# Performance work log

Measured on AMD Instinct MI355X. Metric: run time of the kernel, lower is better.

The kernel has to match this reference:

```python
"""Two-layer interleaved hybrid decoder trunk (post-norm, DeepNorm residual scaling).

Layer i uses token mixer (i mod 2): layer 0 = multi-head latent attention (MLA, DeepSeek-V3 style,
low-rank compressed q / kv latents plus a decoupled rotary key shared across heads), layer 1 =
MoBA block-sparse attention (256-position key blocks, per-query top-3 fully-past blocks chosen by
q . mean(k_block), plus the query's own block with a causal mask, keys/values gathered). Every
mixer is followed by a dense SwiGLU FFN. Each sub-layer: x <- LayerNorm(alpha * x + f(x)).

Inputs:  x (BATCH, SEQ, D_MODEL) float32 plus per-layer stacked weights.
Output:  (BATCH, SEQ, D_MODEL).
"""
import jax, jax.numpy as jnp
from jax import lax

D_MODEL = 1024
BATCH = 1
SEQ = 16384
DEPTH = 2

N_MIXERS = 2
ROPE_THETA = 500000.0
Q_BLOCK = 128
NEG_INF = -1e30
LN_EPS = 1e-5
RMS_EPS = 1e-6
MLA_HEADS = 8
MLA_Q_RANK = 384
MLA_KV_RANK = 256
MLA_NOPE_DIM = 128
MLA_ROPE_DIM = 64
MLA_V_DIM = 128
MLA_QK_DIM = MLA_NOPE_DIM + MLA_ROPE_DIM
MOBA_HEADS = 8
MOBA_HEAD_DIM = D_MODEL // MOBA_HEADS
MOBA_ROT_DIM = MOBA_HEAD_DIM // 4
MOBA_BLOCK = 256
MOBA_TOPK = 3
MOBA_Q_CHUNK = 32
D_FF = -(-(8 * D_MODEL) // (3 * 256)) * 256
DEEPNORM_ALPHA = (2 * DEPTH) ** 0.25
DEEPNORM_BETA = (8 * DEPTH) ** -0.25
N_MLA_LAYERS = (DEPTH + 1) // 2
N_MOBA_LAYERS = DEPTH // 2


def layer_norm(x, g, b):
    xf = x.astype(jnp.float32)
    mu = xf.mean(-1, keepdims=True)
    var = jnp.square(xf - mu).mean(-1, keepdims=True)
    return ((xf - mu) * lax.rsqrt(var + LN_EPS) * g + b).astype(x.dtype)


def rms_norm(x, g):
    xf = x.astype(jnp.float32)
    return (xf * lax.rsqrt(jnp.square(xf).mean(-1, keepdims=True) + RMS_EPS) * g).astype(x.dtype)


def rotary_tables(seq_len, rot_dim):
    inv_freq = ROPE_THETA ** (-jnp.arange(0, rot_dim, 2, dtype=jnp.float32) / rot_dim)
    ang = jnp.arange(seq_len, dtype=jnp.float32)[:, None] * inv_freq[None, :]
    return jnp.cos(ang), jnp.sin(ang)


def apply_rope(x, cos, sin):
    x1, x2 = jnp.split(x, 2, axis=-1)
    out = jnp.concatenate([x1 * cos - x2 * sin, x2 * cos + x1 * sin], axis=-1)
    return out.astype(x.dtype)


def partial_rope(x, cos, sin):
    return jnp.concatenate([apply_rope(x[..., :MOBA_ROT_DIM], cos, sin), x[..., MOBA_ROT_DIM:]], axis=-1)


def mla_mixer(x, cos, sin, w_dqkv, q_norm, w_uq, kv_norm, w_ukv, w_o):
    B, S, _ = x.shape
    H = MLA_HEADS
    lat = x @ w_dqkv
    c_q, c_kv, k_rope = jnp.split(lat, [MLA_Q_RANK, MLA_Q_RANK + MLA_KV_RANK], axis=-1)
    q = (rms_norm(c_q, q_norm) @ w_uq).reshape(B, S, H, MLA_QK_DIM).transpose(0, 2, 1, 3)
    q_nope = q[..., :MLA_NOPE_DIM]
    q_rope = apply_rope(q[..., MLA_NOPE_DIM:], cos, sin)
    k_rope = apply_rope(k_rope, cos, sin)
    kv = (rms_norm(c_kv, kv_norm) @ w_ukv).reshape(B, S, H, MLA_NOPE_DIM + MLA_V_DIM).transpose(0, 2, 1, 3)
    k_nope, v = kv[..., :MLA_NOPE_DIM], kv[..., MLA_NOPE_DIM:]
    scale = MLA_QK_DIM ** -0.5
    kpos = jnp.arange(S)

    def attend_block(i):
        start = i * Q_BLOCK
        qn = lax.dynamic_slice_in_dim(q_nope, start, Q_BLOCK, axis=2)
        qr = lax.dynamic_slice_in_dim(q_rope, start, Q_BLOCK, axis=2)
        s = (jnp.einsum('bhqd,bhkd->bhqk', qn, k_nope)
             + jnp.einsum('bhqr,bkr->bhqk', qr, k_rope)).astype(jnp.float32) * scale
        qpos = start + jnp.arange(Q_BLOCK)
        s = jnp.where(kpos[None, :] <= qpos[:, None], s, NEG_INF)
        p = jax.nn.softmax(s, axis=-1).astype(v.dtype)
        return jnp.einsum('bhqk,bhkv->bhqv', p, v)

    out = lax.map(attend_block, jnp.arange(S // Q_BLOCK))
    out = out.transpose(1, 0, 3, 2, 4).reshape(B, S, H * MLA_V_DIM)
    return out @ w_o


def moba_mixer(x, cos, sin, w_qkv, w_o):
    B, S, _ = x.shape
    H, Dh = MOBA_HEADS, MOBA_HEAD_DIM
    qkv = (x @ w_qkv).reshape(B, S, 3, H, Dh).transpose(2, 0, 3, 1, 4)
    q = partial_rope(qkv[0], cos, sin)
    k = partial_rope(qkv[1], cos, sin)
    v = qkv[2]
    nb = max(-(-S // MOBA_BLOCK), MOBA_TOPK)
    pad = nb * MOBA_BLOCK - S
    k_blocks = jnp.pad(k, ((0, 0), (0, 0), (0, pad), (0, 0))).reshape(B, H, nb, MOBA_BLOCK, Dh)
    v_blocks = jnp.pad(v, ((0, 0), (0, 0), (0, pad), (0, 0))).reshape(B, H, nb, MOBA_BLOCK, Dh)
    k_mean = k_blocks.astype(jnp.float32).mean(axis=3).astype(k.dtype)
    scale = Dh ** -0.5
    bi = jnp.arange(B)[:, None, None, None]
    hi = jnp.arange(H)[None, :, None, None]
    blk_ids = jnp.arange(nb)
    offs = jnp.arange(MOBA_BLOCK)
    n_sel = MOBA_TOPK * MOBA_BLOCK

    def attend_chunk(i):
        start = i * MOBA_Q_CHUNK
        qc = lax.dynamic_slice_in_dim(q, start, MOBA_Q_CHUNK, axis=2)
        qpos = start + jnp.arange(MOBA_Q_CHUNK)
        own = start // MOBA_BLOCK
        gate = jnp.einsum('bhqd,bhnd->bhqn', qc, k_mean).astype(jnp.float32)
        gate = jnp.where(blk_ids < own, gate, NEG_INF)
        _, sel = lax.top_k(gate, MOBA_TOPK)
        sel_valid = sel < own
        k_sel = k_blocks[bi, hi, sel]
        v_sel = v_blocks[bi, hi, sel]
        s_sel = jnp.einsum('bhqd,bhqnkd->bhqnk', qc, k_sel).astype(jnp.float32) * scale
        s_sel = jnp.where(sel_valid[..., None], s_sel, NEG_INF).reshape(B, H, MOBA_Q_CHUNK, n_sel)
        k_own = lax.dynamic_index_in_dim(k_blocks, own, axis=2, keepdims=False)
        v_own = lax.dynamic_index_in_dim(v_blocks, own, axis=2, keepdims=False)
        s_own = jnp.einsum('bhqd,bhkd->bhqk', qc, k_own).astype(jnp.float32) * scale
        kpos = own * MOBA_BLOCK + offs
        s_own = jnp.where(kpos[None, :] <= qpos[:, None], s_own, NEG_INF)
        p = jax.nn.softmax(jnp.concatenate([s_sel, s_own], axis=-1), axis=-1).astype(v.dtype)
        p_sel = p[..., :n_sel].reshape(B, H, MOBA_Q_CHUNK, MOBA_TOPK, MOBA_BLOCK)
        p_own = p[..., n_sel:]
        return (jnp.einsum('bhqnk,bhqnkd->bhqd', p_sel, v_sel)
                + jnp.einsum('bhqk,bhkd->bhqd', p_own, v_own))

    out = lax.map(attend_chunk, jnp.arange(S // MOBA_Q_CHUNK))
    out = out.transpose(1, 0, 3, 2, 4).reshape(B, S, H * Dh)
    return out @ w_o


def swiglu(x, w_in, w_out):
    g, u = jnp.split(x @ w_in, 2, axis=-1)
    return (jax.nn.silu(g) * u) @ w_out


def setup_inputs(seed: int = 0) -> dict:
    key = jax.random.key(seed)
    ks = jax.random.split(key, 20)
    nrm = lambda k, shape, fan_in, gain=1.0: jax.random.normal(k, shape, jnp.float32) * (fan_in ** -0.5) * gain
    gain_vec = lambda k, shape: 1.0 + 0.02 * jax.random.normal(k, shape, jnp.float32)
    Lm, Lb, L = N_MLA_LAYERS, N_MOBA_LAYERS, DEPTH
    return {
        "x": jax.random.normal(ks[0], (BATCH, SEQ, D_MODEL), jnp.float32),
        "mla_w_dqkv": nrm(ks[1], (Lm, D_MODEL, MLA_Q_RANK + MLA_KV_RANK + MLA_ROPE_DIM), D_MODEL),
        "mla_q_norm": gain_vec(ks[2], (Lm, MLA_Q_RANK)),
        "mla_w_uq": nrm(ks[3], (Lm, MLA_Q_RANK, MLA_HEADS * MLA_QK_DIM), MLA_Q_RANK),
        "mla_kv_norm": gain_vec(ks[4], (Lm, MLA_KV_RANK)),
        "mla_w_ukv": nrm(ks[5], (Lm, MLA_KV_RANK, MLA_HEADS * (MLA_NOPE_DIM + MLA_V_DIM)), MLA_KV_RANK),
        "mla_w_o": nrm(ks[6], (Lm, MLA_HEADS * MLA_V_DIM, D_MODEL), MLA_HEADS * MLA_V_DIM, DEEPNORM_BETA),
        "moba_w_qkv": nrm(ks[7], (Lb, D_MODEL, 3 * MOBA_HEADS * MOBA_HEAD_DIM), D_MODEL),
        "moba_w_o": nrm(ks[8], (Lb, MOBA_HEADS * MOBA_HEAD_DIM, D_MODEL), MOBA_HEADS * MOBA_HEAD_DIM, DEEPNORM_BETA),
        "ffn_w_in": nrm(ks[9], (L, D_MODEL, 2 * D_FF), D_MODEL),
        "ffn_w_out": nrm(ks[10], (L, D_FF, D_MODEL), D_FF, DEEPNORM_BETA),
        "ln_mix_g": gain_vec(ks[11], (L, D_MODEL)),
        "ln_mix_b": 0.02 * jax.random.normal(ks[12], (L, D_MODEL), jnp.float32),
        "ln_ffn_g": gain_vec(ks[13], (L, D_MODEL)),
        "ln_ffn_b": 0.02 * jax.random.normal(ks[14], (L, D_MODEL), jnp.float32),
    }


def reference(x, mla_w_dqkv, mla_q_norm, mla_w_uq, mla_kv_norm, mla_w_ukv, mla_w_o,
              moba_w_qkv, moba_w_o, ffn_w_in, ffn_w_out, ln_mix_g, ln_mix_b, ln_ffn_g, ln_ffn_b):
    S = x.shape[1]
    cos_mla, sin_mla = rotary_tables(S, MLA_ROPE_DIM)
    cos_moba, sin_moba = rotary_tables(S, MOBA_ROT_DIM)
    for i in range(DEPTH):
        j = i // N_MIXERS
        if i % N_MIXERS == 0:
            h = mla_mixer(x, cos_mla, sin_mla, mla_w_dqkv[j], mla_q_norm[j], mla_w_uq[j],
                          mla_kv_norm[j], mla_w_ukv[j], mla_w_o[j])
        else:
            h = moba_mixer(x, cos_moba, sin_moba, moba_w_qkv[j], moba_w_o[j])
        x = layer_norm(DEEPNORM_ALPHA * x + h, ln_mix_g[i], ln_mix_b[i])
        x = layer_norm(DEEPNORM_ALPHA * x + swiglu(x, ffn_w_in[i], ffn_w_out[i]), ln_ffn_g[i], ln_ffn_b[i])
    return x
```

## Files before the change

kernel.hip:

```cpp
#include <hip/hip_runtime.h>
#include <hip/hip_cooperative_groups.h>
#include <cstdint>
#include <cstdio>
namespace cg = cooperative_groups;

#ifndef MK_MULTI
#define MK_MULTI 0
#endif
#define PROBE_MASK 0u

#define DI __device__ __forceinline__
typedef unsigned short bf16_t;
typedef short bf16x8 __attribute__((ext_vector_type(8)));
typedef short s16x4 __attribute__((ext_vector_type(4)));
typedef float f32x4 __attribute__((ext_vector_type(4)));
typedef float f32x16 __attribute__((ext_vector_type(16)));
typedef unsigned u32x4 __attribute__((ext_vector_type(4)));
typedef unsigned u32x2 __attribute__((ext_vector_type(2)));

constexpr int S = 16384, DM = 1024, DFF = 2816;
constexpr int NTHR = 512;
constexpr size_t MiB = 1u << 20;
constexpr size_t WS_CTL = 0;
constexpr size_t WS_COSM = 1 * MiB, WS_SINM = 3 * MiB;
// ... 259 lines not shown
constexpr float QSCALE_A = 0.10411754627697264f;
constexpr float QSCALE_B = 0.12751743082459868f;
template <int KK> DI void rs_pre(const bf16_t* A, int lda, int pm) {
    float* rs = (float*)(g_lds + 131072);
    int tid = threadIdx.x; asm volatile("" : "+v"(tid));
    const int row = tid >> 1, half = tid & 1;
    const bf16_t* p = A + (size_t)(pm * BM + row) * lda + half * (KK / 2);
    float ss = 0.f;
#pragma unroll 4
    for (int i = 0; i < KK / 16; ++i) {
        const bf16x8 v = *(const bf16x8*)(p + i * 8);
#pragma unroll
        for (int j = 0; j < 8; ++j) { const float f = bf2f((unsigned short)v[j]); ss += f * f; }
    }
    ss += __shfl_xor(ss, 1);
    if (!half) rs[row] = rsqrtf(ss * (1.0f / KK) + 1e-6f);
}
struct EpiQ {
    const bf16_t* A; bf16_t* Q; const float* cosM; const float* sinM;
    DI void pre(int pm) const { rs_pre<384>(A, 640, pm); }
    DI void operator()(const f32x4 (&acc)[2][2][4][2], int pm, int pn, int wr, int wc, int fr, int fq) const {
        const float* rs = (const float*)(g_lds + 131072);
        EPI_LOOP_BEGIN
            v = v * (rs[rl] * QSCALE_A);
            const int c = col % 192;
            if (c >= 128) { const int i0 = (c - 128) >> 1; v = rope4(v, cosM + row * 32 + i0, sinM + row * 32 + i0); }
            st_bf4(Q + (size_t)row * 1536 + col, v);
        EPI_LOOP_END
    }
};
struct EpiKV {
    const bf16_t* A; bf16_t* KV;
    DI void pre(int pm) const { rs_pre<256>(A, 640, pm); }
    DI void operator()(const f32x4 (&acc)[2][2][4][2], int pm, int pn, int wr, int wc, int fr, int fq) const {
        const float* rs = (const float*)(g_lds + 131072);
        EPI_LOOP_BEGIN
            v = v * rs[rl];
            st_bf4(KV + (size_t)row * 2048 + col, v);
        EPI_LOOP_END
    }
};
struct EpiRes {
    const float* R; float* Y;
    DI void pre(int) const {}
    DI void operator()(const f32x4 (&acc)[2][2][4][2], int pm, int pn, int wr, int wc, int fr, int fq) const {
        EPI_LOOP_BEGIN
            const f32x4 r = *(const f32x4*)(R + (size_t)row * DM + col);
            *(f32x4*)(Y + (size_t)row * DM + col) = r * 1.4142135623730951f + v;
        EPI_LOOP_END
    }
};
struct EpiSwiglu {
    bf16_t* H;
    DI void pre(int) const {}
    DI void operator()(const f32x4 (&acc)[2][2][4][2], int pm, int pn, int wr, int wc, int fr, int fq) const {
#pragma unroll
        for (int ai = 0; ai < 2; ++ai)
#pragma unroll
            for (int m = 0; m < 4; ++m) {
                const int row = pm * BM + ai * HALF + wr * 64 + m * 16 + fr;
#pragma unroll
                for (int bj = 0; bj < 2; ++bj) {
                    const f32x4 g = acc[ai][bj][m][0], u = acc[ai][bj][m][1];
                    f32x4 h;
#pragma unroll
                    for (int j = 0; j < 4; ++j) h[j] = g[j] * __builtin_amdgcn_rcpf(1.0f + __builtin_amdgcn_exp2f(-1.4426950408889634f * g[j])) * u[j];
                    st_bf4(H + (size_t)row * DFF + pn * 128 + bj * 64 + wc * 16 + fq * 4, h);
                }
            }
    }
};
struct EpiMobaQKV {
    bf16_t* QKV; const float* cosB; const float* sinB;
    DI void pre(int) const {}
    DI void operator()(const f32x4 (&acc)[2][2][4][2], int pm, int pn, int wr, int wc, int fr, int fq) const {
        EPI_LOOP_BEGIN
            if (col < 2048) { const int c = col & 127; if (c < 32) { const int i0 = c >> 1; v = rope4(v, cosB + row * 16 + i0, sinB + row * 16 + i0); } }
            if (col < 1024) v = v * QSCALE_B;
            st_bf4(QKV + (size_t)row * 3072 + col, v);
        EPI_LOOP_END
    }
};

constexpr int AL_K0 = 0, AL_KB = 24576, AL_V0 = 49152, AL_VB = 16384, AL_W = 98304;
#define MFMA32(a, b, c) __builtin_amdgcn_mfma_f32_32x32x16_bf16((a), (b), (c), 0, 0, 0)
DI void dma16(const void* g, unsigned ldsoff) {
    __builtin_amdgcn_global_load_lds((const unsigned*)g, (LAS unsigned*)((LAS unsigned char*)g_lds + ldsoff), 16, 0, 0);
}
DI bf16x8 pack8(const f32x16& x, int s) {
    u32x4 w = {cvtpk(x[8 * s], x[8 * s + 1]), cvtpk(x[8 * s + 2], x[8 * s + 3]), cvtpk(x[8 * s + 4], x[8 * s + 5]), cvtpk(x[8 * s + 6], x[8 * s + 7])};
    return __builtin_bit_cast(bf16x8, w);
}
template <int ND> struct KBase { int b[ND == 12 ? 4 : 8]; };
template <int ND> DI KBase<ND> make_kbase(int r32, int hi) {
    KBase<ND> k;
    if constexpr (ND == 12) {
#pragma unroll
        for (int dd = 0; dd < 4; ++dd) k.b[dd] = r32 * 384 + (((dd * 2 + hi) ^ ((r32 >> 1) & 7)) << 4);
    } else {
#pragma unroll
        for (int dd = 0; dd < 8; ++dd) k.b[dd] = r32 * 256 + (((dd * 2 + hi) ^ (r32 & 15)) << 4);
    }
    return k;
}
DI unsigned v_lane_base(int lane) {
    const int i16 = lane & 15, g = lane >> 4, rowq = i16 >> 2, pp = i16 & 3, colblk = g & 1, hi = g >> 1;
    return (unsigned)(hi * 1024 + rowq * 64 + colblk * 32 + pp * 8);
}
template <int ND>
DI void qk_tile(int kbuf_off, const KBase<ND>& kb, const bf16x8* qr, f32x16& p0, f32x16& p1) {
    p0 = f32x16{}; p1 = f32x16{};
    constexpr int RS = (ND == 12) ? 384 : 256;
    const unsigned char* kbuf = g_lds + kbuf_off;
#pragma unroll
    for (int dg = 0; dg < ND / 2; ++dg) {
        bf16x8 b0[2], b1[2];
#pragma unroll
        for (int i = 0; i < 2; ++i) {
            const int d0 = dg * 2 + i;
            const unsigned char* a = (ND == 12) ? (kbuf + kb.b[d0 & 3] + (d0 >> 2) * 128) : (kbuf + kb.b[d0 & 7]);
            b0[i] = *(const bf16x8*)a; b1[i] = *(const bf16x8*)(a + 32 * RS);
        }
#pragma unroll
        for (int i = 0; i < 2; ++i) { p0 = MFMA32(b0[i], qr[dg * 2 + i], p0); p1 = MFMA32(b1[i], qr[dg * 2 + i], p1); }
        __builtin_amdgcn_sched_barrier(0);
    }
}
DI void sm_tile(f32x16& p0, f32x16& p1, f32x16 (&o)[4], float& m, float& l, bool domask, int qrel, float* alw, int r32, int hi, bf16x8& pa0, bf16x8& pa1, bf16x8& pa2, bf16x8& pa3) {
    if (domask) {
        const float NEG = -__builtin_inff();
#pragma unroll
        for (int r = 0; r < 16; ++r) { const int k0 = (r & 3) + 8 * (r >> 2) + 4 * hi; if (k0 > qrel) p0[r] = NEG; if (k0 + 32 > qrel) p1[r] = NEG; }
    }
    float mx = p0[0];
#pragma unroll
    for (int r = 1; r < 16; ++r) mx = fmaxf(mx, p0[r]);
#pragma unroll
    for (int r = 0; r < 16; ++r) mx = fmaxf(mx, p1[r]);
    { auto rr = __builtin_amdgcn_permlane32_swap(__float_as_uint(mx), __float_as_uint(mx), false, false);
      mx = fmaxf(__uint_as_float(rr[0]), __uint_as_float(rr[1])); }
    if (!__all(mx - m <= 11.0f)) {
        const float mn = fmaxf(m, mx);
        const float alpha = __builtin_amdgcn_exp2f(m - mn);
        m = mn; l *= alpha;
        if (hi == 0) alw[r32] = alpha;
        asm volatile("s_waitcnt lgkmcnt(0)" ::: "memory");
#pragma unroll
        for (int r = 0; r < 16; ++r) { const float a = alw[crow(r, hi)];
#pragma unroll
            for (int d0 = 0; d0 < 4; ++d0) o[d0][r] *= a; }
        asm volatile("s_waitcnt lgkmcnt(0)" ::: "memory");
    }
    float ps = 0.f;
#pragma unroll
    for (int r = 0; r < 16; ++r) { p0[r] = __builtin_amdgcn_exp2f(p0[r] - m); ps += p0[r]; }
#pragma unroll
    for (int r = 0; r < 16; ++r) { p1[r] = __builtin_amdgcn_exp2f(p1[r] - m); ps += p1[r]; }
    l += ps;
    pa0 = pack8(p0, 0); pa1 = pack8(p0, 1); pa2 = pack8(p1, 0); pa3 = pack8(p1, 1);
}
DI void pv_tile(unsigned vb, const bf16x8& pa0, const bf16x8& pa1, const bf16x8& pa2, const bf16x8& pa3, f32x16 (&o)[4]) {
#define TRRD(dst, off) asm volatile("ds_read_b64_tr_b16 %0, %1 offset:%2" : "=&v"(dst) : "v"(vb), "i"(off) : "memory")
#define PV_D0(d0) do { s16x4 l0, l1, h0, h1; constexpr int b_ = (d0) * 256; \
        TRRD(l0, b_); TRRD(h0, b_ + 2048); TRRD(l1, b_ + 4096); TRRD(h1, b_ + 6144); \
        asm volatile("s_waitcnt lgkmcnt(0)" ::: "memory"); __builtin_amdgcn_sched_barrier(0); \
        o[d0] = MFMA32(pa0, ((bf16x8){l0[0], l0[1], l0[2], l0[3], h0[0], h0[1], h0[2], h0[3]}), o[d0]); \
        o[d0] = MFMA32(pa1, ((bf16x8){l1[0], l1[1], l1[2], l1[3], h1[0], h1[1], h1[2], h1[3]}), o[d0]); \
        TRRD(l0, b_ + 8192); TRRD(h0, b_ + 10240); TRRD(l1, b_ + 12288); TRRD(h1, b_ + 14336); \
        asm volatile("s_waitcnt lgkmcnt(0)" ::: "memory"); __builtin_amdgcn_sched_barrier(0); \
        o[d0] = MFMA32(pa2, ((bf16x8){l0[0], l0[1], l0[2], l0[3], h0[0], h0[1], h0[2], h0[3]}), o[d0]); \
        o[d0] = MFMA32(pa3, ((bf16x8){l1[0], l1[1], l1[2], l1[3], h1[0], h1[1], h1[2], h1[3]}), o[d0]); } while (0)
    PV_D0(0); PV_D0(1); PV_D0(2); PV_D0(3);
#undef PV_D0
#undef TRRD
}
template <int ND>
DI void attn_tile(int kbuf_off, unsigned vb, const KBase<ND>& kb, const bf16x8* qr, f32x16 (&o)[4], float& m, float& l, bool domask, int qrel, float* alw, int r32, int hi) {
    f32x16 p0, p1; bf16x8 pa0, pa1, pa2, pa3;
    qk_tile<ND>(kbuf_off, kb, qr, p0, p1);
    sm_tile(p0, p1, o, m, l, domask, qrel, alw, r32, hi, pa0, pa1, pa2, pa3);
    pv_tile(vb, pa0, pa1, pa2, pa3, o);
}
#define VM_DRAIN() asm volatile("s_waitcnt vmcnt(0)" ::: "memory")

DI void mla_block(const bf16_t* __restrict__ Q, const bf16_t* __restrict__ KV, const bf16_t* __restrict__ KR, bf16_t* __restrict__ AO, int h, int qb) {
    int tid = threadIdx.x; asm volatile("" : "+v"(tid));
    const int w = __builtin_amdgcn_readfirstlane(tid >> 6), lane = tid & 63, r32 = lane & 31, hi = lane >> 5;
    float* alw = (float*)(g_lds + AL_W + w * 512);
    const int NT = 4 * qb + 4, tmax = 4 * qb + (w >> 1);
    const int row = qb * 256 + w * 32 + r32;
    bf16x8 qr[12];
    { const bf16_t* qp = Q + (size_t)row * 1536 + h * 192 + hi * 8;
#pragma unroll
      for (int d0 = 0; d0 < 12; ++d0) qr[d0] = *(const bf16x8*)(qp + d0 * 16); }
    int ksrc[3], vsrc[2];
#pragma unroll
    for (int i = 0; i < 3; ++i) { const int b = (i * 8 + w) * 1024 + lane * 16, kr = b / 384, pc = (b - kr * 384) >> 4, c = pc ^ ((kr >> 1) & 7);
        ksrc[i] = (c < 16) ? (kr * 2048 + h * 256 + c * 8) : -(kr * 64 + (c - 16) * 8) - 1; }
#pragma unroll
    for (int i = 0; i < 2; ++i) { const int key = (i * 8 + w) * 4 + ((lane >> 2) & 3), col = (lane >> 4) * 32 + (lane & 3) * 8; vsrc[i] = key * 2048 + h * 256 + 128 + col; }
#define MLA_ISSUE(t_, kb_, vb_) do { const bf16_t* kvb_ = KV + (size_t)(t_) * 64 * 2048; const bf16_t* krb_ = KR + (size_t)(t_) * 64 * 64; \
    _Pragma("unroll") for (int i = 0; i < 3; ++i) dma16((ksrc[i] >= 0) ? (const void*)(kvb_ + ksrc[i]) : (const void*)(krb_ + (-ksrc[i] - 1)), AL_K0 + (kb_) * AL_KB + (i * 8 + w) * 1024); \
    _Pragma("unroll") for (int i = 0; i < 2; ++i) dma16(kvb_ + vsrc[i], AL_V0 + (vb_) * AL_VB + (i * 8 + w) * 1024); } while (0)
    f32x16 o[4] = {};
    float m = -1e30f, l = 0.f;
    const unsigned vb0 = (unsigned)(uintptr_t)(g_lds + AL_V0) + v_lane_base(lane);
    const KBase<12> kb = make_kbase<12>(r32, hi);
    MLA_ISSUE(0, 0, 0); VM_DRAIN();
    __syncthreads();
    f32x16 p0, p1; bf16x8 pa0, pa1, pa2, pa3;
    int vb3 = 0;
    if (w < 4) {
#pragma unroll 1
        for (int t = 0; t < NT; ++t) {
            const int vn = (vb3 == 2) ? 0 : vb3 + 1;
            if (t + 1 < NT) MLA_ISSUE(t + 1, (t + 1) & 1, vn);
            if (t <= tmax) {
                qk_tile<12>(AL_K0 + (t & 1) * AL_KB, kb, qr, p0, p1);
                sm_tile(p0, p1, o, m, l, t == tmax, row - t * 64, alw, r32, hi, pa0, pa1, pa2, pa3);
                pv_tile(vb0 + vb3 * AL_VB, pa0, pa1, pa2, pa3, o);
            }
            vb3 = vn;
            VM_DRAIN();
            __syncthreads();
        }
    } else {
        int vprev = 0;
#pragma unroll 1
        for (int t = 0; t < NT; ++t) {
            const int vn = (vb3 == 2) ? 0 : vb3 + 1;
            if (t + 1 < NT) MLA_ISSUE(t + 1, (t + 1) & 1, vn);
            if (t >= 1 && t - 1 <= tmax) {
                sm_tile(p0, p1, o, m, l, t - 1 == tmax, row - (t - 1) * 64, alw, r32, hi, pa0, pa1, pa2, pa3);
                pv_tile(vb0 + vprev * AL_VB, pa0, pa1, pa2, pa3, o);
            }
            if (t <= tmax) qk_tile<12>(AL_K0 + (t & 1) * AL_KB, kb, qr, p0, p1);
            vprev = vb3; vb3 = vn;
            VM_DRAIN();
            __syncthreads();
        }
        if (NT - 1 <= tmax) {
            sm_tile(p0, p1, o, m, l, NT - 1 == tmax, row - (NT - 1) * 64, alw, r32, hi, pa0, pa1, pa2, pa3);
            pv_tile(vb0 + vprev * AL_VB, pa0, pa1, pa2, pa3, o);
        }
    }
#undef MLA_ISSUE
    const float lt = l + __shfl_xor(l, 32);
    if (hi == 0) alw[r32] = __builtin_amdgcn_rcpf(lt);
    asm volatile("s_waitcnt lgkmcnt(0)" ::: "memory");
    bf16_t* Ow = AO + (size_t)(qb * 256 + w * 32) * 1024 + h * 128;
#pragma unroll
    for (int r = 0; r < 16; ++r) { const int orow = crow(r, hi); const float inv = alw[orow];
#pragma unroll
        for (int d0 = 0; d0 < 4; ++d0) { const float v = o[d0][r] * inv; const float vn = __shfl_xor(v, 1);
            if ((r32 & 1) == 0) *(unsigned*)(Ow + (size_t)orow * 1024 + d0 * 32 + r32) = cvtpk(v, vn); } }
    asm volatile("s_waitcnt lgkmcnt(0)" ::: "memory");
}
DI void mla_attn_phase(const Params& P) {
    const bf16_t* Q = (const bf16_t*)(P.ws + WS_Q); const bf16_t* KV = (const bf16_t*)(P.ws + WS_KV); const bf16_t* KR = (const bf16_t*)(P.ws + WS_KR);
    bf16_t* AO = (bf16_t*)(P.ws + WS_AO);
    for (int item = blockIdx.x; item < 256; item += gridDim.x) {
        const int h = item & 7, p = item >> 3;
#pragma unroll 1
        for (int sub = 0; sub < 2; ++sub) mla_block(Q, KV, KR, AO, h, sub ? p : 63 - p);
    }
}

DI void moba_kmean_phase(const Params& P) {
    const bf16_t* QKV = (const bf16_t*)(P.ws + WS_QKV); bf16_t* KMH = (bf16_t*)(P.ws + WS_KMH); bf16_t* KML = (bf16_t*)(P.ws + WS_KML);
    float* red = (float*)g_lds;
    const int tid = threadIdx.x, d = tid & 127, part = tid >> 7;
    for (int item = blockIdx.x; item < 512; item += gridDim.x) {
        const int h = item >> 6, j = item & 63;
        const bf16_t* kp = QKV + (size_t)(j * 256 + part * 64) * 3072 + 1024 + h * 128 + d;
        float s = 0.f;
        for (int i = 0; i < 64; ++i) s += bf2f(kp[(size_t)i * 3072]);
        __syncthreads();
        red[tid] = s;
        __syncthreads();
        if (tid < 128) {
            const float km = ((red[tid] + red[tid + 128]) + (red[tid + 256] + red[tid + 384])) * (1.0f / 256.0f);
            const unsigned hb = cvtpk(km, 0.f) & 0xffffu; const float hf = bf2f((unsigned short)hb);
            const unsigned lb = cvtpk(km - hf, 0.f) & 0xffffu;
            KMH[item * 128 + tid] = (bf16_t)hb; KML[item * 128 + tid] = (bf16_t)lb;
        }
    }
}
#define TOP3_INS(v_, i_) do { const float vv_ = (v_); const int ii_ = (i_); \
    if (vv_ > v1 || (vv_ == v1 && ii_ < i1)) { v3 = v2; i3 = i2; v2 = v1; i2 = i1; v1 = vv_; i1 = ii_; } \
    else if (vv_ > v2 || (vv_ == v2 && ii_ < i2)) { v3 = v2; i3 = i2; v2 = vv_; i2 = ii_; } \
    else if (vv_ > v3 || (vv_ == v3 && ii_ < i3)) { v3 = vv_; i3 = ii_; } } while (0)
DI void moba_gate_phase(const Params& P) {
    const bf16_t* QKV = (const bf16_t*)(P.ws + WS_QKV); const bf16_t* KMH = (const bf16_t*)(P.ws + WS_KMH); const bf16_t* KML = (const bf16_t*)(P.ws + WS_KML);
    unsigned* cnt = (unsigned*)(P.ws + WS_CTL) + CTL_CNT; unsigned short* list = (unsigned short*)(P.ws + WS_LIST); float2* ML = (float2*)(P.ws + WS_ML);
    const int tid = threadIdx.x, w = tid >> 6, lane = tid & 63, r32 = lane & 31, hi = lane >> 5;
    unsigned* lcnt = (unsigned*)g_lds; unsigned* lbase = lcnt + 64;
    for (int item = blockIdx.x; item < 512; item += gridDim.x) {
        const int h = item & 7, tq = item >> 3;
        const int q = tq * 256 + w * 32 + r32;
        float v1 = -3e38f, v2 = -3e38f, v3 = -3e38f; int i1 = 255, i2 = 255, i3 = 255;
        if (tq > 0) {
            bf16x8 qr[8];
            { const bf16_t* qp = QKV + (size_t)q * 3072 + h * 128 + hi * 8;
#pragma unroll
              for (int d0 = 0; d0 < 8; ++d0) qr[d0] = *(const bf16x8*)(qp + d0 * 16); }
#pragma unroll
            for (int u = 0; u < 2; ++u) {
                if (32 * u < tq) {
                    f32x16 g = {};
                    const size_t ko = (size_t)((h * 64 + 32 * u + r32) * 128 + hi * 8);
#pragma unroll
                    for (int d0 = 0; d0 < 8; ++d0) {
                        g = MFMA32(*(const bf16x8*)(KMH + ko + d0 * 16), qr[d0], g);
                        g = MFMA32(*(const bf16x8*)(KML + ko + d0 * 16), qr[d0], g);
                    }
#pragma unroll
                    for (int r = 0; r < 16; ++r) { const int blk = 32 * u + crow(r, hi); if (blk < tq) TOP3_INS(g[r], blk); }
                }
            }
            const float pv1 = __shfl_xor(v1, 32), pv2 = __shfl_xor(v2, 32), pv3 = __shfl_xor(v3, 32);
            const int pi1 = __shfl_xor(i1, 32), pi2 = __shfl_xor(i2, 32), pi3 = __shfl_xor(i3, 32);
            if (pi1 < 255) TOP3_INS(pv1, pi1);
            if (pi2 < 255) TOP3_INS(pv2, pi2);
            if (pi3 < 255) TOP3_INS(pv3, pi3);
        }
        __syncthreads();
        if (tid < 64) { lcnt[tid] = 0u; }
// ... 72 lines not shown
            asm volatile("s_waitcnt lgkmcnt(0)" ::: "memory");
#pragma unroll
            for (int r = 0; r < 16; ++r) { const int orow = crow(r, hi); const float inv = alw[orow]; const unsigned cd = cdw[orow];
                bf16_t* dst = PART + ((size_t)((cd >> 2) * 3 + (cd & 3)) * 8 + h) * 128;
#pragma unroll
                for (int d0 = 0; d0 < 4; ++d0) { const float v = o[d0][r] * inv; const float vn = __shfl_xor(v, 1);
                    if ((r32 & 1) == 0 && cd != 0xffffffffu) *(unsigned*)(dst + d0 * 32 + r32) = cvtpk(v, vn); } }
            asm volatile("s_waitcnt lgkmcnt(0)" ::: "memory");
        }
    }
}
DI void moba_own_phase(const Params& P) {
    bf16_t* QKV = (bf16_t*)(P.ws + WS_QKV);
    const float2* ML = (const float2*)(P.ws + WS_ML); const bf16_t* PART = (const bf16_t*)(P.ws + WS_PART);
    const int tid = threadIdx.x, w = __builtin_amdgcn_readfirstlane(tid >> 6), lane = tid & 63, r32 = lane & 31, hi = lane >> 5;
    float* alw = (float*)(g_lds + AL_W + w * 512);
    const unsigned vb0 = (unsigned)(uintptr_t)(g_lds + AL_V0) + v_lane_base(lane);
    const KBase<8> kb = make_kbase<8>(r32, hi);
    MB_DECL;
    for (int item = blockIdx.x; item < 512; item += gridDim.x) {
        const int h = item & 7, tq = item >> 3;
        const int q = tq * 256 + w * 32 + r32;
        bf16x8 qr[8];
        { const bf16_t* qp = QKV + (size_t)q * 3072 + h * 128 + hi * 8;
#pragma unroll
          for (int d0 = 0; d0 < 8; ++d0) qr[d0] = *(const bf16x8*)(qp + d0 * 16); }
        f32x16 o[4] = {};
        float m = -1e30f, l = 0.f;
        const int tmax = w >> 1;
        MB_ISSUE(tq * 256, 0); VM_DRAIN();
        __syncthreads();
#pragma unroll 1
        for (int t = 0; t < 4; ++t) {
            const int b = t & 1;
            if (t + 1 < 4) MB_ISSUE(tq * 256 + (t + 1) * 64, b ^ 1);
            if (t <= tmax) attn_tile<8>(AL_K0 + b * AL_KB, vb0 + b * AL_VB, kb, qr, o, m, l, t == tmax, w * 32 + r32 - t * 64, alw, r32, hi);
            VM_DRAIN();
            __syncthreads();
        }
        const float lt = l + __shfl_xor(l, 32);
        const float2* mlp = ML + (size_t)(q * 8 + h) * 3;
        const float2 a0 = mlp[0], a1 = mlp[1], a2 = mlp[2];
        const float M = fmaxf(fmaxf(m, a0.x), fmaxf(a1.x, a2.x));
        const float wo = __builtin_amdgcn_exp2f(m - M);
        const float w0 = a0.y > 0.f ? a0.y * __builtin_amdgcn_exp2f(a0.x - M) : 0.f;
        const float w1 = a1.y > 0.f ? a1.y * __builtin_amdgcn_exp2f(a1.x - M) : 0.f;
        const float w2 = a2.y > 0.f ? a2.y * __builtin_amdgcn_exp2f(a2.x - M) : 0.f;
        const float inv = __builtin_amdgcn_rcpf(lt * wo + w0 + w1 + w2);
        if (hi == 0) { alw[r32] = wo * inv; alw[32 + r32] = w0 * inv; alw[64 + r32] = w1 * inv; alw[96 + r32] = w2 * inv; }
        asm volatile("s_waitcnt lgkmcnt(0)" ::: "memory");
        float* ob = (float*)g_lds + w * (32 * 68);
        const int rr = lane >> 1, cs = (lane & 1) * 32;
        const float c1 = alw[32 + rr], c2 = alw[64 + rr], c3 = alw[96 + rr];
        bf16_t* Ow = QKV + (size_t)(tq * 256 + w * 32 + rr) * 3072 + h * 128 + cs;
        const bf16_t* pp = PART + ((size_t)(tq * 256 + w * 32 + rr) * 24 + h) * 128 + cs;
#pragma unroll
        for (int half = 0; half < 2; ++half) {
#pragma unroll
            for (int r = 0; r < 16; ++r) { const int orow = crow(r, hi); const float c0 = alw[orow];
                ob[orow * 68 + r32] = o[2 * half][r] * c0; ob[orow * 68 + 32 + r32] = o[2 * half + 1][r] * c0; }
            asm volatile("s_waitcnt lgkmcnt(0)" ::: "memory");
            bf16x8 s0[4], s1[4], s2[4];
#pragma unroll
            for (int i = 0; i < 4; ++i) { s0[i] = *(const bf16x8*)(pp + half * 64 + i * 8); s1[i] = *(const bf16x8*)(pp + 1024 + half * 64 + i * 8); s2[i] = *(const bf16x8*)(pp + 2048 + half * 64 + i * 8); }
#pragma unroll
            for (int i = 0; i < 4; ++i) {
                const f32x4 a = *(const f32x4*)(ob + rr * 68 + cs + i * 8), bq = *(const f32x4*)(ob + rr * 68 + cs + i * 8 + 4);
                float v[8] = {a[0], a[1], a[2], a[3], bq[0], bq[1], bq[2], bq[3]};
#pragma unroll
                for (int j = 0; j < 8; ++j) {
                    v[j] += (c1 > 0.f) ? c1 * bf2f((unsigned short)s0[i][j]) : 0.f;
                    v[j] += (c2 > 0.f) ? c2 * bf2f((unsigned short)s1[i][j]) : 0.f;
                    v[j] += (c3 > 0.f) ? c3 * bf2f((unsigned short)s2[i][j]) : 0.f;
                }
                u32x4 wv = {cvtpk(v[0], v[1]), cvtpk(v[2], v[3]), cvtpk(v[4], v[5]), cvtpk(v[6], v[7])};
                *(u32x4*)(Ow + half * 64 + i * 8) = wv;
            }
            asm volatile("s_waitcnt lgkmcnt(0)" ::: "memory");
        }
        __syncthreads();
    }
}

constexpr int NPHASE = 19;
__global__ void __launch_bounds__(NTHR) fwd_megakernel(Params P) {
    unsigned char* ws = P.ws;
    const float* cosM = (const float*)(ws + WS_COSM); const float* sinM = (const float*)(ws + WS_SINM);
    const float* cosB = (const float*)(ws + WS_COSB); const float* sinB = (const float*)(ws + WS_SINB);
    bf16_t* XB = (bf16_t*)(ws + WS_XB);
    float* XF = P.out;
    const int lo = P.ph_lo, hi = P.ph_hi;
#define IN(k) (lo <= (k) && (k) < hi)
#define SEAM(k) do { if (IN(k) && IN((k) + 1)) cg::this_grid().sync(); } while (0)
    if (IN(0)) prep_phase(P);
    SEAM(0);
    if (IN(1)) { EpiLat e{(bf16_t*)(ws + WS_LAT), (bf16_t*)(ws + WS_KR), cosM, sinM};
        gemm_phase(XB, 1024, (const bf16_t*)(ws + WS_W0_DQKV), 1024, 64, 3, e); }
    SEAM(1);
    if (IN(2)) {
        { EpiQ e{(const bf16_t*)(ws + WS_LAT), (bf16_t*)(ws + WS_Q), cosM, sinM};
          gemm_phase((const bf16_t*)(ws + WS_LAT), 640, (const bf16_t*)(ws + WS_W0_UQ), 384, 64, 6, e); }
        { EpiKV e{(const bf16_t*)(ws + WS_LAT) + 384, (bf16_t*)(ws + WS_KV)};
          gemm_phase((const bf16_t*)(ws + WS_LAT) + 384, 640, (const bf16_t*)(ws + WS_W0_UKV), 256, 64, 8, e, 128); }
    }
    SEAM(2);
    if (IN(3)) mla_attn_phase(P);
    SEAM(3);
    if (IN(4)) { EpiRes e{P.in[0], (float*)(ws + WS_Y)};
        gemm_phase((const bf16_t*)(ws + WS_AO), 1024, (const bf16_t*)(ws + WS_W0_O), 1024, 64, 4, e); }
    SEAM(4);
    if (IN(5)) ln_phase((const float*)(ws + WS_Y), P.in[11], P.in[12], XF, XB);
    SEAM(5);
    if (IN(6)) { EpiSwiglu e{(bf16_t*)(ws + WS_H)};
        gemm_phase(XB, 1024, (const bf16_t*)(ws + WS_W0_IN), 1024, 64, 22, e); }
    SEAM(6);
    if (IN(7)) { EpiRes e{XF, (float*)(ws + WS_Y)};
        gemm_phase((const bf16_t*)(ws + WS_H), DFF, (const bf16_t*)(ws + WS_W0_OUT), DFF, 64, 4, e); }
    SEAM(7);
    if (IN(8)) ln_phase((const float*)(ws + WS_Y), P.in[13], P.in[14], XF, XB);
    SEAM(8);
    if (IN(9)) { EpiMobaQKV e{(bf16_t*)(ws + WS_QKV), cosB, sinB};
        gemm_phase(XB, 1024, (const bf16_t*)(ws + WS_W1_QKV), 1024, 64, 12, e); }
    SEAM(9);
    if (IN(10)) moba_kmean_phase(P);
    SEAM(10);
    if (IN(11)) moba_gate_phase(P);
    SEAM(11);
    if (IN(12)) moba_sel_phase(P);
    SEAM(12);
    if (IN(13)) moba_own_phase(P);
    SEAM(13);
    if (IN(14)) { EpiRes e{XF, (float*)(ws + WS_Y1)};
        gemm_phase((const bf16_t*)(ws + WS_QKV), 3072, (const bf16_t*)(ws + WS_W1_O), 1024, 64, 4, e); }
    SEAM(14);
    if (IN(15)) ln_phase((const float*)(ws + WS_Y1), P.in[11] + DM, P.in[12] + DM, XF, XB);
    SEAM(15);
    if (IN(16)) { EpiSwiglu e{(bf16_t*)(ws + WS_H)};
        gemm_phase(XB, 1024, (const bf16_t*)(ws + WS_W1_IN), 1024, 64, 22, e); }
    SEAM(16);
    if (IN(17)) { EpiRes e{XF, (float*)(ws + WS_Y)};
        gemm_phase((const bf16_t*)(ws + WS_H), DFF, (const bf16_t*)(ws + WS_W1_OUT), DFF, 64, 4, e); }
    SEAM(17);
    if (IN(18)) ln_phase((const float*)(ws + WS_Y), P.in[13] + DM, P.in[14] + DM, XF, nullptr);
#undef IN
#undef SEAM
}

extern "C" void kernel_launch(void* const* d_in, const int* in_sizes, int n_in, void* d_out, int out_size, void* d_ws, size_t ws_size, hipStream_t stream) {
    static int grid = 0;
    if (grid == 0) {
        if (n_in != 15 || out_size != S * DM || ws_size < WS_END) { fprintf(stderr, "kernel_launch: unexpected shapes (n_in %d out %d ws %zu)\n", n_in, out_size, ws_size); grid = -1; return; }
        int dev = 0, cus = 0, per_cu = 0;
        (void)hipGetDevice(&dev);
        (void)hipDeviceGetAttribute(&cus, hipDeviceAttributeMultiprocessorCount, dev);
        (void)hipFuncSetAttribute((const void*)fwd_megakernel, hipFuncAttributeMaxDynamicSharedMemorySize, LDS_BYTES);
        (void)hipOccupancyMaxActiveBlocksPerMultiprocessor(&per_cu, (const void*)fwd_megakernel, NTHR, LDS_BYTES);
        if (per_cu < 1) per_cu = 1;
        grid = cus * per_cu;
        if (grid <= 0) grid = 256;
    }
    if (grid < 0) return;
    (void)hipMemsetAsync((char*)d_ws + WS_CTL, 0, 1 * MiB, stream);
    Params p{};
    for (int i = 0; i < 15; ++i) p.in[i] = (const float*)d_in[i];
    p.out = (float*)d_out; p.ws = (unsigned char*)d_ws;
#if MK_MULTI
    for (int ph = 0; ph < NPHASE; ++ph) {
        p.ph_lo = ph; p.ph_hi = ph + 1;
        for (int rep = 0; rep < (((PROBE_MASK >> ph) & 1u) ? 2 : 1); ++rep)
            hipLaunchKernelGGL(fwd_megakernel, dim3(grid), dim3(NTHR), LDS_BYTES, stream, p);
#ifdef PROBE_GROUP
        if (ph == 13) {
            (void)hipMemsetAsync((char*)d_ws + WS_CTL, 0, 1 * MiB, stream);
            for (int ph2 = 9; ph2 <= 13; ++ph2) { p.ph_lo = ph2; p.ph_hi = ph2 + 1; hipLaunchKernelGGL(fwd_megakernel, dim3(grid), dim3(NTHR), LDS_BYTES, stream, p); }
        }
#endif
    }
#else
    p.ph_lo = 0; p.ph_hi = NPHASE;
    void* args[] = {&p};
    hipError_t e = hipLaunchCooperativeKernel((const void*)fwd_megakernel, dim3(grid), dim3(NTHR), args, LDS_BYTES, stream);
    if (e != hipSuccess) fprintf(stderr, "cooperative launch failed: %s (grid %d)\n", hipGetErrorString(e), grid);
#endif
}
```

Baseline: 2.535 ms.

## Replace grid sync with hierarchical per-XCD barrier and simplify MLA attention pipeline

Swaps cooperative-groups grid sync between phases for a custom two-level barrier: blocks first gather per XCD, then one leader per XCD joins a top-level counter, with spin timeouts. The MLA attention loop drops its warp-specialised software pipelining (waves 4-7 offset by one tile, triple-buffered V) in favour of a plain double-buffered fused attn_tile, and the LDS alpha scratch moves down. The max reduction uses shfl_xor instead of permlane32_swap. The intent is cheaper inter-phase syncs; the risks are losing QK/softmax overlap in MLA and correctness hazards in the hand-rolled barrier.

```diff
diff --git a/kernel.hip b/kernel.hip
--- a/kernel.hip
+++ b/kernel.hip
@@ -365,7 +365,7 @@
     }
 };
 
-constexpr int AL_K0 = 0, AL_KB = 24576, AL_V0 = 49152, AL_VB = 16384, AL_W = 98304;
+constexpr int AL_K0 = 0, AL_KB = 24576, AL_V0 = 49152, AL_VB = 16384, AL_W = 81920;
 #define MFMA32(a, b, c) __builtin_amdgcn_mfma_f32_32x32x16_bf16((a), (b), (c), 0, 0, 0)
 DI void dma16(const void* g, unsigned ldsoff) {
     __builtin_amdgcn_global_load_lds((const unsigned*)g, (LAS unsigned*)((LAS unsigned char*)g_lds + ldsoff), 16, 0, 0);
@@ -391,8 +391,8 @@
     return (unsigned)(hi * 1024 + rowq * 64 + colblk * 32 + pp * 8);
 }
 template <int ND>
-DI void qk_tile(int kbuf_off, const KBase<ND>& kb, const bf16x8* qr, f32x16& p0, f32x16& p1) {
-    p0 = f32x16{}; p1 = f32x16{};
+DI void attn_tile(int kbuf_off, unsigned vb, const KBase<ND>& kb, const bf16x8* qr, f32x16 (&o)[4], float& m, float& l, bool domask, int qrel, float* alw, int r32, int hi) {
+    f32x16 p0 = {}, p1 = {};
     constexpr int RS = (ND == 12) ? 384 : 256;
     const unsigned char* kbuf = g_lds + kbuf_off;
 #pragma unroll
@@ -408,8 +408,6 @@
         for (int i = 0; i < 2; ++i) { p0 = MFMA32(b0[i], qr[dg * 2 + i], p0); p1 = MFMA32(b1[i], qr[dg * 2 + i], p1); }
         __builtin_amdgcn_sched_barrier(0);
     }
-}
-DI void sm_tile(f32x16& p0, f32x16& p1, f32x16 (&o)[4], float& m, float& l, bool domask, int qrel, float* alw, int r32, int hi, bf16x8& pa0, bf16x8& pa1, bf16x8& pa2, bf16x8& pa3) {
     if (domask) {
         const float NEG = -__builtin_inff();
 #pragma unroll
@@ -420,8 +418,7 @@
     for (int r = 1; r < 16; ++r) mx = fmaxf(mx, p0[r]);
 #pragma unroll
     for (int r = 0; r < 16; ++r) mx = fmaxf(mx, p1[r]);
-    { auto rr = __builtin_amdgcn_permlane32_swap(__float_as_uint(mx), __float_as_uint(mx), false, false);
-      mx = fmaxf(__uint_as_float(rr[0]), __uint_as_float(rr[1])); }
+    mx = fmaxf(mx, __shfl_xor(mx, 32));
     if (!__all(mx - m <= 11.0f)) {
         const float mn = fmaxf(m, mx);
         const float alpha = __builtin_amdgcn_exp2f(m - mn);
@@ -440,9 +437,7 @@
 #pragma unroll
     for (int r = 0; r < 16; ++r) { p1[r] = __builtin_amdgcn_exp2f(p1[r] - m); ps += p1[r]; }
     l += ps;
-    pa0 = pack8(p0, 0); pa1 = pack8(p0, 1); pa2 = pack8(p1, 0); pa3 = pack8(p1, 1);
-}
-DI void pv_tile(unsigned vb, const bf16x8& pa0, const bf16x8& pa1, const bf16x8& pa2, const bf16x8& pa3, f32x16 (&o)[4]) {
+    const bf16x8 pa0 = pack8(p0, 0), pa1 = pack8(p0, 1), pa2 = pack8(p1, 0), pa3 = pack8(p1, 1);
 #define TRRD(dst, off) asm volatile("ds_read_b64_tr_b16 %0, %1 offset:%2" : "=&v"(dst) : "v"(vb), "i"(off) : "memory")
 #define PV_D0(d0) do { s16x4 l0, l1, h0, h1; constexpr int b_ = (d0) * 256; \
         TRRD(l0, b_); TRRD(h0, b_ + 2048); TRRD(l1, b_ + 4096); TRRD(h1, b_ + 6144); \
@@ -457,13 +452,6 @@
 #undef PV_D0
 #undef TRRD
 }
-template <int ND>
-DI void attn_tile(int kbuf_off, unsigned vb, const KBase<ND>& kb, const bf16x8* qr, f32x16 (&o)[4], float& m, float& l, bool domask, int qrel, float* alw, int r32, int hi) {
-    f32x16 p0, p1; bf16x8 pa0, pa1, pa2, pa3;
-    qk_tile<ND>(kbuf_off, kb, qr, p0, p1);
-    sm_tile(p0, p1, o, m, l, domask, qrel, alw, r32, hi, pa0, pa1, pa2, pa3);
-    pv_tile(vb, pa0, pa1, pa2, pa3, o);
-}
 #define VM_DRAIN() asm volatile("s_waitcnt vmcnt(0)" ::: "memory")
 
 DI void mla_block(const bf16_t* __restrict__ Q, const bf16_t* __restrict__ KV, const bf16_t* __restrict__ KR, bf16_t* __restrict__ AO, int h, int qb) {
@@ -482,50 +470,22 @@
         ksrc[i] = (c < 16) ? (kr * 2048 + h * 256 + c * 8) : -(kr * 64 + (c - 16) * 8) - 1; }
 #pragma unroll
     for (int i = 0; i < 2; ++i) { const int key = (i * 8 + w) * 4 + ((lane >> 2) & 3), col = (lane >> 4) * 32 + (lane & 3) * 8; vsrc[i] = key * 2048 + h * 256 + 128 + col; }
-#define MLA_ISSUE(t_, kb_, vb_) do { const bf16_t* kvb_ = KV + (size_t)(t_) * 64 * 2048; const bf16_t* krb_ = KR + (size_t)(t_) * 64 * 64; \
-    _Pragma("unroll") for (int i = 0; i < 3; ++i) dma16((ksrc[i] >= 0) ? (const void*)(kvb_ + ksrc[i]) : (const void*)(krb_ + (-ksrc[i] - 1)), AL_K0 + (kb_) * AL_KB + (i * 8 + w) * 1024); \
-    _Pragma("unroll") for (int i = 0; i < 2; ++i) dma16(kvb_ + vsrc[i], AL_V0 + (vb_) * AL_VB + (i * 8 + w) * 1024); } while (0)
+#define MLA_ISSUE(t_, b_) do { const bf16_t* kvb_ = KV + (size_t)(t_) * 64 * 2048; const bf16_t* krb_ = KR + (size_t)(t_) * 64 * 64; \
+    _Pragma("unroll") for (int i = 0; i < 3; ++i) dma16((ksrc[i] >= 0) ? (const void*)(kvb_ + ksrc[i]) : (const void*)(krb_ + (-ksrc[i] - 1)), AL_K0 + (b_) * AL_KB + (i * 8 + w) * 1024); \
+    _Pragma("unroll") for (int i = 0; i < 2; ++i) dma16(kvb_ + vsrc[i], AL_V0 + (b_) * AL_VB + (i * 8 + w) * 1024); } while (0)
     f32x16 o[4] = {};
     float m = -1e30f, l = 0.f;
     const unsigned vb0 = (unsigned)(uintptr_t)(g_lds + AL_V0) + v_lane_base(lane);
     const KBase<12> kb = make_kbase<12>(r32, hi);
-    MLA_ISSUE(0, 0, 0); VM_DRAIN();
+    MLA_ISSUE(0, 0); VM_DRAIN();
     __syncthreads();
-    f32x16 p0, p1; bf16x8 pa0, pa1, pa2, pa3;
-    int vb3 = 0;
-    if (w < 4) {
 #pragma unroll 1
-        for (int t = 0; t < NT; ++t) {
-            const int vn = (vb3 == 2) ? 0 : vb3 + 1;
-            if (t + 1 < NT) MLA_ISSUE(t + 1, (t + 1) & 1, vn);
-            if (t <= tmax) {
-                qk_tile<12>(AL_K0 + (t & 1) * AL_KB, kb, qr, p0, p1);
-                sm_tile(p0, p1, o, m, l, t == tmax, row - t * 64, alw, r32, hi, pa0, pa1, pa2, pa3);
-                pv_tile(vb0 + vb3 * AL_VB, pa0, pa1, pa2, pa3, o);
-            }
-            vb3 = vn;
-            VM_DRAIN();
-            __syncthreads();
-        }
-    } else {
-        int vprev = 0;
-#pragma unroll 1
-        for (int t = 0; t < NT; ++t) {
-            const int vn = (vb3 == 2) ? 0 : vb3 + 1;
-            if (t + 1 < NT) MLA_ISSUE(t + 1, (t + 1) & 1, vn);
-            if (t >= 1 && t - 1 <= tmax) {
-                sm_tile(p0, p1, o, m, l, t - 1 == tmax, row - (t - 1) * 64, alw, r32, hi, pa0, pa1, pa2, pa3);
-                pv_tile(vb0 + vprev * AL_VB, pa0, pa1, pa2, pa3, o);
-            }
-            if (t <= tmax) qk_tile<12>(AL_K0 + (t & 1) * AL_KB, kb, qr, p0, p1);
-            vprev = vb3; vb3 = vn;
-            VM_DRAIN();
-            __syncthreads();
-        }
-        if (NT - 1 <= tmax) {
-            sm_tile(p0, p1, o, m, l, NT - 1 == tmax, row - (NT - 1) * 64, alw, r32, hi, pa0, pa1, pa2, pa3);
-            pv_tile(vb0 + vprev * AL_VB, pa0, pa1, pa2, pa3, o);
-        }
+    for (int t = 0; t < NT; ++t) {
+        const int b = t & 1;
+        if (t + 1 < NT) MLA_ISSUE(t + 1, b ^ 1);
+        if (t <= tmax) attn_tile<12>(AL_K0 + b * AL_KB, vb0 + b * AL_VB, kb, qr, o, m, l, t == tmax, row - t * 64, alw, r32, hi);
+        VM_DRAIN();
+        __syncthreads();
     }
 #undef MLA_ISSUE
     const float lt = l + __shfl_xor(l, 32);
@@ -764,6 +724,66 @@
     }
 }
 
+#define XB_TMO      128
+#define XB_XCNT(j)  (256  + 64 * (j))
+#define XB_XSUB(j)  (1280 + 64 * (j))
+#define XB_XGEN(j)  (2304 + 64 * (j))
+#define XB_TOP      3328
+#define XB_TOPGEN   3392
+#define XB_SPIN_CAP (1u << 18)
+DI unsigned xb_ld(unsigned* p)              { return __hip_atomic_load(p, __ATOMIC_RELAXED, __HIP_MEMORY_SCOPE_AGENT); }
+DI unsigned xb_add(unsigned* p, unsigned v) { return __hip_atomic_fetch_add(p, v, __ATOMIC_RELAXED, __HIP_MEMORY_SCOPE_AGENT); }
+DI unsigned xb_xcc_id() { return (unsigned)__builtin_amdgcn_s_getreg((3 << 11) | 20) & 0xFu; }
+#define XB_SPIN(cond, bar) do { unsigned _sp = 0; while (cond) { __builtin_amdgcn_s_sleep(1); \
+    if ((++_sp & 255u) == 0u) { if (xb_ld(&(bar)[XB_TMO])) break; if (_sp > XB_SPIN_CAP) { atomicAdd(&(bar)[XB_TMO], 1u); break; } } } } while (0)
+struct XcdBarrier { unsigned* bar; unsigned x; volatile LAS unsigned* st; };
+DI XcdBarrier xcd_barrier_post(unsigned* bar, volatile LAS unsigned* st) {
+    XcdBarrier b; b.bar = bar; b.x = xb_xcc_id(); b.st = st;
+    if (threadIdx.x == 0) (void)xb_add(&bar[XB_XCNT(b.x)], 1u);
+    return b;
+}
+DI void xcd_barrier_complete(unsigned* bar, unsigned x, unsigned& nloc, unsigned& nx) {
+    const unsigned G = gridDim.x * gridDim.y * gridDim.z;
+    unsigned sum, cnt, mine, sp = 0u;
+    for (;;) {
+        sum = 0u; cnt = 0u; mine = 0u;
+#pragma unroll
+        for (unsigned j = 0; j < 16; ++j) { const unsigned c = xb_ld(&bar[XB_XCNT(j)]); sum += c; cnt += (c > 0u) ? 1u : 0u; mine = (j == x) ? c : mine; }
+        if (sum == G) break;
+        __builtin_amdgcn_s_sleep(1);
+        if ((++sp & 255u) == 0u) { if (xb_ld(&bar[XB_TMO])) break; if (sp > XB_SPIN_CAP) { atomicAdd(&bar[XB_TMO], 1u); break; } }
+    }
+    nloc = mine > 0u ? mine : 1u; nx = cnt > 0u ? cnt : 1u;
+}
+DI void xcd_barrier(const XcdBarrier& b) {
+    asm volatile("s_waitcnt vmcnt(0)" ::: "memory");
+    __syncthreads();
+    if (threadIdx.x == 0) {
+        unsigned* bar = b.bar;
+        __builtin_amdgcn_s_waitcnt(0);
+        unsigned nloc = b.st[0], nx = b.st[1];
+        if (nloc == 0u) { xcd_barrier_complete(bar, b.x, nloc, nx); b.st[0] = nloc; b.st[1] = nx; }
+        const unsigned old = xb_add(&bar[XB_XSUB(b.x)], 1u);
+        const unsigned gen = old / nloc;
+        if (old + 1u == (gen + 1u) * nloc) {
+            __builtin_amdgcn_fence(__ATOMIC_RELEASE, "agent");
+            asm volatile("s_waitcnt vmcnt(0)" ::: "memory");
+            const unsigned og = xb_add(&bar[XB_TOP], 1u);
+            const unsigned tg = og / nx;
+            if (og + 1u == (tg + 1u) * nx) xb_add(&bar[XB_TOPGEN], 1u);
+            else XB_SPIN(xb_ld(&bar[XB_TOPGEN]) == tg, bar);
+            __builtin_amdgcn_fence(__ATOMIC_ACQUIRE, "agent");
+            xb_add(&bar[XB_XGEN(b.x)], 1u);
+            asm volatile("s_waitcnt vmcnt(0)" ::: "memory");
+        } else {
+            XB_SPIN(xb_ld(&bar[XB_XGEN(b.x)]) == gen, bar);
+            __builtin_amdgcn_fence(__ATOMIC_ACQUIRE, "agent");
+            asm volatile("s_waitcnt vmcnt(0)" ::: "memory");
+        }
+    }
+    __syncthreads();
+}
+
 constexpr int NPHASE = 19;
 __global__ void __launch_bounds__(NTHR) fwd_megakernel(Params P) {
     unsigned char* ws = P.ws;
@@ -773,7 +793,13 @@
     float* XF = P.out;
     const int lo = P.ph_lo, hi = P.ph_hi;
 #define IN(k) (lo <= (k) && (k) < hi)
-#define SEAM(k) do { if (IN(k) && IN((k) + 1)) cg::this_grid().sync(); } while (0)
+    volatile LAS unsigned* xst = (volatile LAS unsigned*)((LAS unsigned char*)g_lds + 131072 + 4096);
+    if (threadIdx.x < 2) xst[threadIdx.x] = 0u;
+    __syncthreads();
+    XcdBarrier xbar; xbar.bar = (unsigned*)(ws + WS_CTL) + 4096; xbar.x = 0; xbar.st = xst;
+    if (hi - lo > 1) xbar = xcd_barrier_post((unsigned*)(ws + WS_CTL) + 4096, xst);
+    if (lo < 0) cg::this_grid().sync();
+#define SEAM(k) do { if (IN(k) && IN((k) + 1)) xcd_barrier(xbar); } while (0)
     if (IN(0)) prep_phase(P);
     SEAM(0);
     if (IN(1)) { EpiLat e{(bf16_t*)(ws + WS_LAT), (bf16_t*)(ws + WS_KR), cosM, sinM};
@@ -851,12 +877,6 @@
         p.ph_lo = ph; p.ph_hi = ph + 1;
         for (int rep = 0; rep < (((PROBE_MASK >> ph) & 1u) ? 2 : 1); ++rep)
             hipLaunchKernelGGL(fwd_megakernel, dim3(grid), dim3(NTHR), LDS_BYTES, stream, p);
-#ifdef PROBE_GROUP
-        if (ph == 13) {
-            (void)hipMemsetAsync((char*)d_ws + WS_CTL, 0, 1 * MiB, stream);
-            for (int ph2 = 9; ph2 <= 13; ++ph2) { p.ph_lo = ph2; p.ph_hi = ph2 + 1; hipLaunchKernelGGL(fwd_megakernel, dim3(grid), dim3(NTHR), LDS_BYTES, stream, p); }
-        }
-#endif
     }
 #else
     p.ph_lo = 0; p.ph_hi = NPHASE;
```

Result: faster. 2.093 ms (-17.4%).
